# Performance work log

Measured on AMD Instinct MI355X. Metric: run time of the kernel, lower is better.

## Reference

```python
import math
import jax, jax.numpy as jnp
from jax import lax


D_MODEL = 1024
BATCH = 4
SEQ = 4096
DEPTH = 1
DEC_BATCH = 128
DEC_SEQ = 1
PAST_LEN = 8192

HEAD_DIM = 64
MIX_WIDTH = D_MODEL
N_HEADS_A = MIX_WIDTH // 2 // HEAD_DIM
N_HEADS_B = MIX_WIDTH // 2 // HEAD_DIM
N_KV_B = N_HEADS_B // 4
GQA_GROUP = N_HEADS_B // N_KV_B
A_PATTERNS = ((128, 1), (512, 4), (2048, 16))
A_WINDOW_MAX = 2048
B_WINDOW = 128
BLK = 128
D_FF = 2816
NUM_BUCKETS = 32
MAX_DISTANCE = 2048
N_HEADS_TOTAL = N_HEADS_A + N_HEADS_B
ALPHA = (2 * DEPTH) ** 0.25
BETA = (8 * DEPTH) ** -0.25
LN_EPS = 1e-5
NEG = -1e30
SCALE = HEAD_DIM ** -0.5
PROJ_COLS = 3 * N_HEADS_A * HEAD_DIM + N_HEADS_B * HEAD_DIM + 2 * N_KV_B * HEAD_DIM


def t5_bucket(n):
    max_exact = NUM_BUCKETS // 2
    nf = jnp.maximum(n, 1).astype(jnp.float32)
    large = max_exact + (jnp.log(nf / max_exact) / math.log(MAX_DISTANCE / max_exact)
                         * (NUM_BUCKETS - max_exact)).astype(jnp.int32)
    return jnp.where(n < max_exact, n, jnp.minimum(large, NUM_BUCKETS - 1))


def layer_norm(x, g, b):
    xf = x.astype(jnp.float32)
    mu = jnp.mean(xf, -1, keepdims=True)
    var = jnp.mean(jnp.square(xf - mu), -1, keepdims=True)
    return ((xf - mu) * lax.rsqrt(var + LN_EPS) * g + b).astype(x.dtype)


def swiglu(h, wg, wu, wd):
    return (jax.nn.silu(h @ wg) * (h @ wu)) @ wd


def softmax_parts(s, sink):
    m = jnp.max(s, -1, keepdims=True)
    if sink is not None:
        m = jnp.maximum(m, sink)
    p = jnp.exp(s - m)
    den = jnp.sum(p, -1, keepdims=True)
    if sink is not None:
        den = den + jnp.exp(sink - m)
    return p, den, m


def banded_attn(q, k, v, bias_heads, step, win_units, sink):
    N, L, Hk, G, hd = q.shape
    nb = L // BLK
    qb = q.reshape(N, nb, BLK, Hk, G, hd)
    kb = k.reshape(N, nb, BLK, Hk, hd)
    vb = v.reshape(N, nb, BLK, Hk, hd)
    pad = ((0, 0), (1, 0), (0, 0), (0, 0), (0, 0))
    kk = jnp.concatenate([jnp.pad(kb, pad)[:, :-1], kb], axis=2)
    vv = jnp.concatenate([jnp.pad(vb, pad)[:, :-1], vb], axis=2)
    dist = jnp.arange(BLK)[:, None] + BLK - jnp.arange(2 * BLK)[None, :]
    valid = (dist >= 0) & (dist <= win_units)
    bias = bias_heads[t5_bucket(jnp.maximum(dist, 0) * step)].astype(jnp.float32)
    bias = jnp.where(valid[..., None], bias, NEG)
    bias = bias.transpose(2, 0, 1).reshape(Hk, G, BLK, 2 * BLK)
    first = (jnp.arange(nb)[:, None] == 0) & (jnp.arange(2 * BLK)[None, :] < BLK)
    s = jnp.einsum('nbqhgd,nbkhd->nbhgqk', qb, kk).astype(jnp.float32) * SCALE + bias
    s = jnp.where(first[None, :, None, None, None, :], NEG, s)
    sink_b = None if sink is None else sink.astype(jnp.float32).reshape(1, 1, Hk, G, 1, 1)
    p, den, m = softmax_parts(s, sink_b)
    o = jnp.einsum('nbhgqk,nbkhd->nbqhgd', p, vv.astype(jnp.float32))
    o = o / den[..., 0].transpose(0, 1, 4, 2, 3)[..., None]
    lse = (m + jnp.log(den))[..., 0].transpose(0, 1, 4, 2, 3)
    return o.reshape(N, L, Hk, G, hd), lse.reshape(N, L, Hk, G)


def gathered_attn(q, kfull, vfull, base, bias_heads, step, win_units, sink):
    N, T, Hk, G, hd = q.shape
    i = jnp.arange(win_units + 1)
    idx = base + jnp.arange(T)[:, None] - step * i[None, :]
    valid = idx >= 0
    idxc = jnp.maximum(idx, 0)
    kg = kfull[:, idxc]
    vg = vfull[:, idxc]
    bias = bias_heads[t5_bucket(i * step)].astype(jnp.float32).T.reshape(Hk, G, win_units + 1)
    s = jnp.einsum('nthgd,ntkhd->nthgk', q, kg).astype(jnp.float32) * SCALE + bias
    s = jnp.where(valid[None, :, None, None, :], s, NEG)
    sink_b = None if sink is None else sink.astype(jnp.float32).reshape(1, 1, Hk, G, 1)
    p, den, m = softmax_parts(s, sink_b)
    o = jnp.einsum('nthgk,ntkhd->nthgd', p, vg.astype(jnp.float32)) / den
    return o, (m + jnp.log(den))[..., 0]


def split_proj(h, w_in):
    na = N_HEADS_A * HEAD_DIM
    nq = N_HEADS_B * HEAD_DIM
    nkv = N_KV_B * HEAD_DIM
    pre = h.shape[:-1]
    proj = h @ w_in
    qa, ka, va, qb, kb, vb = jnp.split(proj, [na, 2 * na, 3 * na, 3 * na + nq, 3 * na + nq + nkv], axis=-1)
    return (qa.reshape(*pre, N_HEADS_A, HEAD_DIM), ka.reshape(*pre, N_HEADS_A, HEAD_DIM),
            va.reshape(*pre, N_HEADS_A, HEAD_DIM), qb.reshape(*pre, N_KV_B, GQA_GROUP, HEAD_DIM),
            kb.reshape(*pre, N_KV_B, HEAD_DIM), vb.reshape(*pre, N_KV_B, HEAD_DIM))


def merge_branches(outs, lses):
    w = jax.nn.softmax(jnp.stack(lses), axis=0)
    return jnp.einsum('rbsh,rbshd->bshd', w, jnp.stack(outs))


def mixer_prompt(h, w_in, w_out, sinks, rel_bias):
    Bn, S, _ = h.shape
    qa, ka, va, qb, kb, vb = split_proj(h, w_in)
    outs, lses = [], []
    for window, dil in A_PATTERNS:
        L = S // dil
        Lp = -(-L // BLK) * BLK

        def to_res(t):
            t = t.reshape(Bn, L, dil, N_HEADS_A, HEAD_DIM).transpose(0, 2, 1, 3, 4)
            t = t.reshape(Bn * dil, L, N_HEADS_A, HEAD_DIM)
            return jnp.pad(t, ((0, 0), (0, Lp - L), (0, 0), (0, 0)))

        o, lse = banded_attn(to_res(qa)[:, :, :, None, :], to_res(ka), to_res(va),
                             rel_bias[:, :N_HEADS_A], dil, window // dil, None)
        o = o[:, :L, :, 0].reshape(Bn, dil, L, N_HEADS_A, HEAD_DIM).transpose(0, 2, 1, 3, 4)
        lse = lse[:, :L, :, 0].reshape(Bn, dil, L, N_HEADS_A).transpose(0, 2, 1, 3)
        outs.append(o.reshape(Bn, S, N_HEADS_A, HEAD_DIM))
        lses.append(lse.reshape(Bn, S, N_HEADS_A))
    oa = merge_branches(outs, lses)
    ob, _ = banded_attn(qb, kb, vb, rel_bias[:, N_HEADS_A:], 1, B_WINDOW, sinks)
    mixed = jnp.concatenate([oa.reshape(Bn, S, -1), ob.reshape(Bn, S, -1)], -1).astype(h.dtype)
    ra = min(A_WINDOW_MAX, S)
    rb = min(B_WINDOW, S)
    return mixed @ w_out, ka[:, S - ra:], va[:, S - ra:], kb[:, S - rb:], vb[:, S - rb:]


def mixer_sample(h, ca_k, ca_v, cb_k, cb_v, w_in, w_out, sinks, rel_bias):
    Bn, T, _ = h.shape
    qa, ka, va, qb, kb, vb = split_proj(h, w_in)
    kfa = jnp.concatenate([ca_k, ka.astype(ca_k.dtype)], 1)
    vfa = jnp.concatenate([ca_v, va.astype(ca_v.dtype)], 1)
    outs, lses = [], []
    for window, dil in A_PATTERNS:
        o, lse = gathered_attn(qa[:, :, :, None, :], kfa, vfa, ca_k.shape[1],
                               rel_bias[:, :N_HEADS_A], dil, window // dil, None)
        outs.append(o[:, :, :, 0])
        lses.append(lse[:, :, :, 0])
    oa = merge_branches(outs, lses)
    kfb = jnp.concatenate([cb_k, kb.astype(cb_k.dtype)], 1)
    vfb = jnp.concatenate([cb_v, vb.astype(cb_v.dtype)], 1)
    ob, _ = gathered_attn(qb, kfb, vfb, cb_k.shape[1], rel_bias[:, N_HEADS_A:], 1, B_WINDOW, sinks)
    mixed = jnp.concatenate([oa.reshape(Bn, T, -1), ob.reshape(Bn, T, -1)], -1).astype(h.dtype)
    return mixed @ w_out, ka, va, kb, vb


def trunk(x, c, mixer, w_ada, b_ada, ffn1_wg, ffn1_wu, ffn1_wd, ffn2_wg, ffn2_wu, ffn2_wd, ln_g, ln_b):
    ak, av, bk, bv = [], [], [], []
    for l in range(DEPTH):
        mod = (jax.nn.silu(c) @ w_ada[l] + b_ada[l]).reshape(c.shape[0], 9, 1, D_MODEL)
        h = x * (1 + mod[:, 1]) + mod[:, 0]
        x = layer_norm(ALPHA * x + 0.5 * mod[:, 2] * swiglu(h, ffn1_wg[l], ffn1_wu[l], ffn1_wd[l]),
                       ln_g[l, 0], ln_b[l, 0])
        h = x * (1 + mod[:, 4]) + mod[:, 3]
        out, k_a, v_a, k_b, v_b = mixer(l, h)
        x = layer_norm(ALPHA * x + mod[:, 5] * out, ln_g[l, 1], ln_b[l, 1])
        h = x * (1 + mod[:, 7]) + mod[:, 6]
        x = layer_norm(ALPHA * x + 0.5 * mod[:, 8] * swiglu(h, ffn2_wg[l], ffn2_wu[l], ffn2_wd[l]),
                       ln_g[l, 2], ln_b[l, 2])
        ak.append(k_a); av.append(v_a); bk.append(k_b); bv.append(v_b)
    return x, jnp.stack(ak), jnp.stack(av), jnp.stack(bk), jnp.stack(bv)


def setup_inputs(seed: int = 0) -> dict:
    key = jax.random.key(seed)
    ks = jax.random.split(key, 24)

    def nrm(k, shape, s):
        return jax.random.normal(k, shape, jnp.float32) * s

    a_rows = min(A_WINDOW_MAX, PAST_LEN)
    b_rows = min(B_WINDOW, PAST_LEN)
    na = N_HEADS_A * HEAD_DIM
    nq = N_HEADS_B * HEAD_DIM
    nkv = N_KV_B * HEAD_DIM
    col_scale = jnp.concatenate([jnp.ones((2 * na,), jnp.float32), jnp.full((na,), BETA, jnp.float32),
                                 jnp.ones((nq + nkv,), jnp.float32), jnp.full((nkv,), BETA, jnp.float32)])
    return {
        "x_prompt": nrm(ks[0], (BATCH, SEQ, D_MODEL), 1.0),
        "x_sample": nrm(ks[1], (DEC_BATCH, DEC_SEQ, D_MODEL), 1.0),
        "cache_a_k": nrm(ks[2], (DEPTH, DEC_BATCH, a_rows, N_HEADS_A, HEAD_DIM), 1.0),
        "cache_a_v": nrm(ks[3], (DEPTH, DEC_BATCH, a_rows, N_HEADS_A, HEAD_DIM), BETA),
        "cache_b_k": nrm(ks[4], (DEPTH, DEC_BATCH, b_rows, N_KV_B, HEAD_DIM), 1.0),
        "cache_b_v": nrm(ks[5], (DEPTH, DEC_BATCH, b_rows, N_KV_B, HEAD_DIM), BETA),
        "c_prompt": nrm(ks[6], (BATCH, D_MODEL), 1.0),
        "c_sample": nrm(ks[7], (DEC_BATCH, D_MODEL), 1.0),
        "rel_bias": nrm(ks[8], (NUM_BUCKETS, N_HEADS_TOTAL), 0.5),
        "w_ada": nrm(ks[9], (DEPTH, D_MODEL, 9 * D_MODEL), 0.5 * D_MODEL ** -0.5),
        "b_ada": nrm(ks[10], (DEPTH, 9 * D_MODEL), 0.02),
        "ffn1_wg": nrm(ks[11], (DEPTH, D_MODEL, D_FF), D_MODEL ** -0.5),
        "ffn1_wu": nrm(ks[12], (DEPTH, D_MODEL, D_FF), D_MODEL ** -0.5),
        "ffn1_wd": nrm(ks[13], (DEPTH, D_FF, D_MODEL), BETA * D_FF ** -0.5),
        "w_in": nrm(ks[14], (DEPTH, D_MODEL, PROJ_COLS), D_MODEL ** -0.5) * col_scale,
        "w_out": nrm(ks[15], (DEPTH, MIX_WIDTH, D_MODEL), BETA * MIX_WIDTH ** -0.5),
        "sinks": nrm(ks[16], (DEPTH, N_HEADS_B), 0.5),
        "ffn2_wg": nrm(ks[17], (DEPTH, D_MODEL, D_FF), D_MODEL ** -0.5),
        "ffn2_wu": nrm(ks[18], (DEPTH, D_MODEL, D_FF), D_MODEL ** -0.5),
        "ffn2_wd": nrm(ks[19], (DEPTH, D_FF, D_MODEL), BETA * D_FF ** -0.5),
        "ln_g": 1.0 + nrm(ks[20], (DEPTH, 3, D_MODEL), 0.05),
        "ln_b": nrm(ks[21], (DEPTH, 3, D_MODEL), 0.05),
    }


def reference(x_prompt, x_sample, cache_a_k, cache_a_v, cache_b_k, cache_b_v, c_prompt, c_sample,
              rel_bias, w_ada, b_ada, ffn1_wg, ffn1_wu, ffn1_wd, w_in, w_out, sinks,
              ffn2_wg, ffn2_wu, ffn2_wd, ln_g, ln_b):
    def mix_p(l, h):
        return mixer_prompt(h, w_in[l], w_out[l], sinks[l], rel_bias)

    def mix_s(l, h):
        return mixer_sample(h, cache_a_k[l], cache_a_v[l], cache_b_k[l], cache_b_v[l],
# ... rest of the reference not shown
```

## Files before the change

### kernel.hip

```cpp
#include <hip/hip_runtime.h>
#include <cstdio>
#include <cstdint>
#include <cstddef>
namespace pg8 {
#define PG8_LAS __attribute__((address_space(3)))
typedef unsigned short bf16_t;
typedef short bf16x8 __attribute__((ext_vector_type(8)));
typedef float f32x4 __attribute__((ext_vector_type(4)));
typedef unsigned u32x4 __attribute__((ext_vector_type(4)));
constexpr int BM = 256, BK = 64, HALF = 128, HTB = HALF * BK * 2  , STAGE_BYTES = 8 * HTB, NXCD = 8, WGM = 8;

__host__ __device__ __forceinline__ int lds_byte(int r, int c) { const int st = (r >> 4) * 2 + (c >> 5), rr = r & 15, cc = c & 31, ob = rr * 64 + cc * 2; return st * 1024 + (ob ^ (((ob >> 9) & 1) << 5)); }
__host__ __device__ __forceinline__ void stage_rc(int b, int& R, int& C) { const int st = b / 1024, sb = b % 1024, swz = sb ^ (((sb >> 9) & 1) << 5); R = (st >> 1) * 16 + swz / 64; C = (st & 1) * 32 + (swz % 64) / 2; }
__host__ __device__ __forceinline__ int perm32(int rho) { const int n = rho >> 4, i = rho & 15; return 8 * (i >> 2) + 4 * n + (i & 3); }

struct Unit { int pm, pn, k0, nt; };
struct Gemm { const bf16_t* A; const bf16_t* Bt; int M, N, K; int sa, sb; int wid; };
__device__ __forceinline__ int fresh_lane() { int z = 0; asm volatile("" : "+v"(z)); return (int)__builtin_amdgcn_mbcnt_hi(~0u, __builtin_amdgcn_mbcnt_lo(~0u, (unsigned)z)); }
typedef int v4i_t __attribute__((ext_vector_type(4)));
typedef int v8i_t __attribute__((ext_vector_type(8)));
template <bool FP8> struct FragT;
template <> struct FragT<false> {
    struct A { bf16x8 k[2]; };
    static __device__ __forceinline__ void load(A& d, const PG8_LAS unsigned char* p) { d.k[0] = *(const PG8_LAS bf16x8*)p; d.k[1] = *(const PG8_LAS bf16x8*)(p + 1024); }
// ... 23 lines not shown
    __host__ __device__ bool next(int i, Unit& u) const {
        const long L = (long)i * so.G + so.c;
        if (L < so.nwg) return so.next(i, u);
        const int j = (int)(L - so.nwg); if (j >= nsplit) return false;
        u.pm = 64; u.pn = j & 3; u.k0 = (j >> 2) * SL; u.nt = SL; return true;
    }
    __device__ __forceinline__ void a_ready(const Unit&) const {}
    __device__ __forceinline__ void done(const Unit&) const {}
};
__device__ __forceinline__ unsigned cvt_pk_bf16(float lo, float hi) { unsigned r; asm volatile("v_cvt_pk_bf16_f32 %0, %1, %2" : "=v"(r) : "v"(lo), "v"(hi)); return r; }
typedef float f32x2 __attribute__((ext_vector_type(2)));
typedef float f32x2 __attribute__((ext_vector_type(2)));
struct EpiF32 {
    static constexpr bool PERM = false, AFTER_DRAIN = false;
    float* O; int ldc; const float* bias;
    __device__ __forceinline__ void operator()(const f32x4 (&acc)[2][2][4][2], const Unit& u, int wr, int wc, int fr, int fq) const {
        const int row0 = u.pm * BM + wr * 64 + fr, col0 = u.pn * BM + wc * 32 + 4 * fq;
        f32x4 bv[2][2];
#pragma unroll
        for (int bj = 0; bj < 2; ++bj)
#pragma unroll
            for (int n = 0; n < 2; ++n) bv[bj][n] = bias ? *(const f32x4*)(bias + col0 + bj * HALF + n * 16) : (f32x4){0.f, 0.f, 0.f, 0.f};
#pragma unroll
        for (int ai = 0; ai < 2; ++ai)
#pragma unroll
            for (int m = 0; m < 4; ++m) { float* rowp = O + (size_t)(row0 + ai * HALF + m * 16) * ldc + col0;
#pragma unroll
                for (int bj = 0; bj < 2; ++bj)
#pragma unroll
                    for (int n = 0; n < 2; ++n) *(f32x4*)(rowp + bj * HALF + n * 16) = acc[ai][bj][m][n] + bv[bj][n]; }
    }
};
struct EpiF32Z {
    static constexpr bool PERM = false, AFTER_DRAIN = false;
    float* Z; float* SLAB;
    __device__ __forceinline__ void operator()(const f32x4 (&acc)[2][2][4][2], const Unit& u, int wr, int wc, int fr, int fq) const {
        const int col0 = u.pn * BM + wc * 32 + 4 * fq;
        if (u.pm < 64) {
#pragma unroll
            for (int ai = 0; ai < 2; ++ai)
#pragma unroll
                for (int m = 0; m < 4; ++m) { float* rowp = Z + (size_t)(u.pm * BM + wr * 64 + fr + ai * HALF + m * 16) * 1024 + col0;
#pragma unroll
                    for (int bj = 0; bj < 2; ++bj)
#pragma unroll
                        for (int n = 0; n < 2; ++n) *(f32x4*)(rowp + bj * HALF + n * 16) = acc[ai][bj][m][n]; }
        } else {
            float* sl = SLAB + (size_t)(u.k0 / u.nt) * (128 * 1024);
#pragma unroll
            for (int m = 0; m < 4; ++m) { float* rowp = sl + (size_t)(wr * 64 + fr + m * 16) * 1024 + col0;
#pragma unroll
                for (int bj = 0; bj < 2; ++bj)
#pragma unroll
                    for (int n = 0; n < 2; ++n) *(f32x4*)(rowp + bj * HALF + n * 16) = acc[0][bj][m][n]; }
        }
    }
};
__device__ __forceinline__ float silu_mul(float g, float u) { return g * u * __builtin_amdgcn_rcpf(1.0f + __builtin_amdgcn_exp2f(-1.4426950408889634f * g)); }
__device__ __forceinline__ unsigned pk4_fp8(float a, float b, float c, float d) {
    a = __builtin_amdgcn_fmed3f(a, -448.f, 448.f); b = __builtin_amdgcn_fmed3f(b, -448.f, 448.f); c = __builtin_amdgcn_fmed3f(c, -448.f, 448.f); d = __builtin_amdgcn_fmed3f(d, -448.f, 448.f);
    unsigned w = 0u; w = __builtin_amdgcn_cvt_pk_fp8_f32(a, b, w, false); w = __builtin_amdgcn_cvt_pk_fp8_f32(c, d, w, true); return w; }
template <bool F8OUT> struct EpiSwiGLU {
    static constexpr bool PERM = true, AFTER_DRAIN = false;
    bf16_t* O; int ldc;
    __device__ __forceinline__ void operator()(const f32x4 (&acc)[2][2][4][2], const Unit& u, int wr, int wc, int fr, int fq) const {
        const int row0 = u.pm * BM + wr * 64 + fr, col0 = u.pn * HALF + wc * 32 + 8 * fq;
#pragma unroll
        for (int ai = 0; ai < 2; ++ai)
#pragma unroll
            for (int m = 0; m < 4; ++m) { bf16_t* rowp = O + (size_t)(row0 + ai * HALF + m * 16) * ldc + col0;
                const f32x4 g0 = acc[ai][0][m][0], g1 = acc[ai][0][m][1], u0 = acc[ai][1][m][0], u1 = acc[ai][1][m][1];
                if constexpr (F8OUT) { unsigned char* rp8 = (unsigned char*)O + (size_t)(row0 + ai * HALF + m * 16) * ldc + col0; typedef unsigned u32x2v __attribute__((ext_vector_type(2))); u32x2v w;
                    w.x = pk4_fp8(8.f * silu_mul(g0[0], u0[0]), 8.f * silu_mul(g0[1], u0[1]), 8.f * silu_mul(g0[2], u0[2]), 8.f * silu_mul(g0[3], u0[3]));
                    w.y = pk4_fp8(8.f * silu_mul(g1[0], u1[0]), 8.f * silu_mul(g1[1], u1[1]), 8.f * silu_mul(g1[2], u1[2]), 8.f * silu_mul(g1[3], u1[3]));
                    *(u32x2v*)rp8 = w; }
                else { u32x4 w; w.x = cvt_pk_bf16(silu_mul(g0[0], u0[0]), silu_mul(g0[1], u0[1])); w.y = cvt_pk_bf16(silu_mul(g0[2], u0[2]), silu_mul(g0[3], u0[3]));
                w.z = cvt_pk_bf16(silu_mul(g1[0], u1[0]), silu_mul(g1[1], u1[1])); w.w = cvt_pk_bf16(silu_mul(g1[2], u1[2]), silu_mul(g1[3], u1[3]));
                *(u32x4*)rowp = w; } }
    }
};
struct EpiQKV {
    static constexpr bool PERM = true, AFTER_DRAIN = false;
    bf16_t* O;
    float* sq;
    float *pak, *pav, *pbk, *pbv, *sak, *sav, *sbk, *sbv;
    float qscale;
    __device__ __forceinline__ void operator()(const f32x4 (&acc)[2][2][4][2], const Unit& u, int wr, int wc, int fr, int fq) const {
// ... 285 lines not shown
    const int c = lane & 7;
#pragma unroll
    for (int j = 0; j < 4; ++j) { const int n = (lane >> 3) + 8 * j; const LAS float* s = scr + (8 * c) * 33 + n;
        if constexpr (F8) { v2u o; o.x = pg8::pk4_fp8(s[0 * 33] * wscale, s[1 * 33] * wscale, s[2 * 33] * wscale, s[3 * 33] * wscale); o.y = pg8::pk4_fp8(s[4 * 33] * wscale, s[5 * 33] * wscale, s[6 * 33] * wscale, s[7 * 33] * wscale);
            *(GAS v2u*)((unsigned char*)WT + (size_t)(drow0 + n) * K + k0 + 8 * c) = o; }
        else { v4u o; o.x = pk2(s[0 * 33], s[1 * 33]); o.y = pk2(s[2 * 33], s[3 * 33]); o.z = pk2(s[4 * 33], s[5 * 33]); o.w = pk2(s[6 * 33], s[7 * 33]);
        *(GAS v4u*)(WT + (size_t)(drow0 + n) * K + k0 + 8 * c) = o; } }
    LDS_WAIT(); asm volatile("" ::: "memory");
}
template <bool GU, bool F8>
__device__ __forceinline__ bool p0_matrix(int& r, const float* W, int K, int N, bf16* WT, int half, float wscale, LAS float* scr, int lane) {
    const int nblk = N / 32, items = (K / 64) * nblk;
    if (r >= items) { r -= items; return false; }
    const int kb = r / nblk, nb = r % nblk, n0 = 32 * nb;
    const int drow0 = GU ? (256 * (n0 >> 7) + (n0 & 127) + half * 128) : n0;
    p0_transpose_item<F8>(W, K, N, WT, 64 * kb, n0, drow0, wscale, scr, lane);
    return true;
}
__device__ __forceinline__ int seq_of_row(int row) { return row < MP ? (row >> 12) : (4 + row - MP); }

typedef float f32x2_t __attribute__((ext_vector_type(2))); typedef __bf16 bf16x2_t __attribute__((ext_vector_type(2)));
__device__ __forceinline__ unsigned cvtpk(float lo, float hi) { f32x2_t v = {lo, hi}; bf16x2_t b = __builtin_convertvector(v, bf16x2_t); return __builtin_bit_cast(unsigned, b); }
#define PACK8(X, S) __builtin_bit_cast(bf16x8, (v4u){cvtpk((X)[8 * (S) + 0], (X)[8 * (S) + 1]), cvtpk((X)[8 * (S) + 2], (X)[8 * (S) + 3]), cvtpk((X)[8 * (S) + 4], (X)[8 * (S) + 5]), cvtpk((X)[8 * (S) + 6], (X)[8 * (S) + 7])})
__device__ __forceinline__ int t5_bucket(int n) {
    if (n < 16) return n;
    int b = 16;
    b += (n >= 22); b += (n >= 30); b += (n >= 40); b += (n >= 54); b += (n >= 73); b += (n >= 99); b += (n >= 134); b += (n >= 182);
    b += (n >= 246); b += (n >= 332); b += (n >= 450); b += (n >= 609); b += (n >= 825); b += (n >= 1117); b += (n >= 1513);
    return b;
}
__device__ __forceinline__ void band_task(const bf16* Qb, const bf16* Kb, const bf16* Vb, size_t stride, int j0, const LAS float* tab, bool has_sink, float sink2,
                                          f32x16 (&o)[2], float& lse2) {
    const int lane = pg8::fresh_lane(), q = lane & 31, hi = lane >> 5;
    bf16x8 qf[4];
    { const bf16* qrow = Qb + (size_t)(j0 + q) * stride + 8 * hi;
#pragma unroll
      for (int d0 = 0; d0 < 4; ++d0) qf[d0] = *(const bf16x8*)(qrow + 16 * d0); }
    const int pr = (q & ~12) | ((q & 4) << 1) | ((q & 8) >> 1);
    const int tb = 8 * hi - q + 31;
    f32x16 s[5];
#pragma unroll
    for (int kt = 0; kt < 5; ++kt) {
        int jj = j0 - 128 + 32 * kt + pr; jj = jj < 0 ? 0 : jj;
        const bf16* krow = Kb + (size_t)jj * stride + 8 * hi;
        bf16x8 kf[4];
#pragma unroll
        for (int d0 = 0; d0 < 4; ++d0) kf[d0] = *(const bf16x8*)(krow + 16 * d0);
        f32x16 c;
#pragma unroll
        for (int r = 0; r < 16; ++r) c[r] = tab[tb + 32 * kt + 16 * (r >> 3) + (r & 7)];
#pragma unroll
        for (int d0 = 0; d0 < 4; ++d0) c = __builtin_amdgcn_mfma_f32_32x32x16_bf16(kf[d0], qf[d0], c, 0, 0, 0);
        if (j0 < 128) {
#pragma unroll
            for (int r = 0; r < 16; ++r) { const int jr = j0 - 128 + 32 * kt + 16 * (r >> 3) + 8 * hi + (r & 7); if (jr < 0) c[r] = NEGV; }
        }
        s[kt] = c;
    }
    float m = s[0][0];
#pragma unroll
    for (int kt = 0; kt < 5; ++kt)
#pragma unroll
        for (int r = 0; r < 16; ++r) m = fmaxf(m, s[kt][r]);
    m = fmaxf(m, __shfl_xor(m, 32));
    if (has_sink) m = fmaxf(m, sink2);
    float den = 0.f;
#pragma unroll
    for (int kt = 0; kt < 5; ++kt)
#pragma unroll
        for (int r = 0; r < 16; ++r) { const float p = __builtin_amdgcn_exp2f(s[kt][r] - m); s[kt][r] = p; den += p; }
    den += __shfl_xor(den, 32);
    if (has_sink) den += __builtin_amdgcn_exp2f(sink2 - m);
    bf16x8 I0, I1;
#pragma unroll
    for (int j = 0; j < 8; ++j) { const bool on = (((q >> 3) & 1) == hi) && ((q & 7) == j);
        I0[j] = (on && (q >> 4) == 0) ? (short)0x3F80 : (short)0; I1[j] = (on && (q >> 4) == 1) ? (short)0x3F80 : (short)0; }
    o[0] = (f32x16){}; o[1] = (f32x16){};
#pragma unroll
    for (int kt = 0; kt < 5; ++kt) {
        int jj = j0 - 128 + 32 * kt + pr; jj = jj < 0 ? 0 : jj;
        const bf16* vrow = Vb + (size_t)jj * stride + 8 * hi;
        bf16x8 vf[4];
#pragma unroll
        for (int d0 = 0; d0 < 4; ++d0) vf[d0] = *(const bf16x8*)(vrow + 16 * d0);
        f32x16 X0 = (f32x16){}, X1 = (f32x16){};
        X0 = __builtin_amdgcn_mfma_f32_32x32x16_bf16(vf[0], I0, X0, 0, 0, 0); X0 = __builtin_amdgcn_mfma_f32_32x32x16_bf16(vf[1], I1, X0, 0, 0, 0);
        X1 = __builtin_amdgcn_mfma_f32_32x32x16_bf16(vf[2], I0, X1, 0, 0, 0); X1 = __builtin_amdgcn_mfma_f32_32x32x16_bf16(vf[3], I1, X1, 0, 0, 0);
        { const bf16x8 pa = PACK8(s[kt], 0); o[0] = __builtin_amdgcn_mfma_f32_32x32x16_bf16(PACK8(X0, 0), pa, o[0], 0, 0, 0); o[1] = __builtin_amdgcn_mfma_f32_32x32x16_bf16(PACK8(X1, 0), pa, o[1], 0, 0, 0); }
        { const bf16x8 pa = PACK8(s[kt], 1); o[0] = __builtin_amdgcn_mfma_f32_32x32x16_bf16(PACK8(X0, 1), pa, o[0], 0, 0, 0); o[1] = __builtin_amdgcn_mfma_f32_32x32x16_bf16(PACK8(X1, 1), pa, o[1], 0, 0, 0); }
    }
    const float inv = 1.0f / den;
#pragma unroll
    for (int r = 0; r < 16; ++r) { o[0][r] *= inv; o[1][r] *= inv; }
    lse2 = m + __builtin_log2f(den);
}
__device__ __forceinline__ void sample_task(bool isB, int n, int h, const float* sq, const float* rel_bias, const float* sinks,
                                            const float* cache_k, const float* cache_v, const float* own_k, const float* own_v, bf16* mix, LAS float* pbuf) {
    const int lane = pg8::fresh_lane();
    f32x4 qv[16];
    { const f32x4* qp = (const f32x4*)(sq + (size_t)n * 1024 + (isB ? 512 : 0) + h * 64);
#pragma unroll
      for (int i = 0; i < 16; ++i) qv[i] = qp[i]; }
    const int nvis = isB ? 129 : 321, npass = isB ? 3 : 6;
    const int rowstride = isB ? 128 : 512, nrows = isB ? 128 : 2048, hcol = isB ? (h >> 2) * 64 : h * 64;
    const float* ck = cache_k + (size_t)n * nrows * rowstride + hcol;
    const float* cv = cache_v + (size_t)n * nrows * rowstride + hcol;
    const float* ok = own_k + (size_t)n * rowstride + hcol;
    const float* ov = own_v + (size_t)n * rowstride + hcol;
    const int bcol = isB ? 8 + h : h;
    float lmax = NEGV;
#pragma unroll 1
    for (int pass = 0; pass < npass; ++pass) {
        const int v = pass * 64 + lane; const bool valid = v < nvis;
        int dl = isB ? v : (v < 129 ? v : (v < 225 ? 128 + 4 * (v - 128) : 512 + 16 * (v - 224)));
        if (!valid) dl = 0;
        const f32x4* kp = (const f32x4*)(dl == 0 ? ok : ck + (size_t)(nrows - dl) * rowstride);
        float dot = 0.f;
#pragma unroll
        for (int i = 0; i < 16; ++i) { const f32x4 kk = kp[i]; dot += (kk[0] * qv[i][0] + kk[1] * qv[i][1]) + (kk[2] * qv[i][2] + kk[3] * qv[i][3]); }
        float lm = 0.f;
        if (!isB) { const int mult = (dl <= 128 ? 1 : 0) + ((dl <= 512 && (dl & 3) == 0) ? 1 : 0) + ((dl & 15) == 0 ? 1 : 0); lm = mult == 3 ? 1.5849625007211562f : (mult == 2 ? 1.0f : 0.f); }
        float s = dot + rel_bias[t5_bucket(dl) * 16 + bcol] * LOG2E + lm;
        s = valid ? s : NEGV;
        pbuf[v] = s; lmax = fmaxf(lmax, s);
    }
    float m = wave_max(lmax);
    const float sink2 = isB ? sinks[h] * LOG2E : NEGV;
    if (isB) m = fmaxf(m, sink2);
    float den = 0.f;
    LDS_WAIT(); asm volatile("" ::: "memory");
#pragma unroll 1
    for (int pass = 0; pass < npass; ++pass) { const int v = pass * 64 + lane; const float p = __builtin_amdgcn_exp2f(pbuf[v] - m); den += p; pbuf[v] = p; }
    den = wave_sum(den);
    if (isB) den += __builtin_amdgcn_exp2f(sink2 - m);
    LDS_WAIT(); asm volatile("" ::: "memory");
    const int dch = lane & 15, g = lane >> 4;
    f32x4 acc = (f32x4){0.f, 0.f, 0.f, 0.f};
    const int nit = (nvis + 3) >> 2;
#pragma unroll 8
    for (int it = 0; it < nit; ++it) {
        const int v = 4 * it + g;
        if (v < nvis) {
            const int dl = isB ? v : (v < 129 ? v : (v < 225 ? 128 + 4 * (v - 128) : 512 + 16 * (v - 224)));
            const float* vp = dl == 0 ? ov : cv + (size_t)(nrows - dl) * rowstride;
            const f32x4 val = *(const f32x4*)(vp + 4 * dch);
            acc += val * pbuf[v];
        }
    }
#pragma unroll
    for (int e = 0; e < 4; ++e) { float t = acc[e]; t += __shfl_xor(t, 16); t += __shfl_xor(t, 32); acc[e] = t; }
    LDS_WAIT(); asm volatile("" ::: "memory");
    if (g == 0) { const float inv = 1.0f / den; v2u w; w.x = pk2(acc[0] * inv, acc[1] * inv); w.y = pk2(acc[2] * inv, acc[3] * inv);
        *(v2u*)(mix + (size_t)(MP + n) * D + (isB ? 512 : 0) + h * 64 + 4 * dch) = w; }
}

template <int HMODE  , int NSLAB>
__device__ __forceinline__ void ln_rows(const Frame& F, const float* xp, const float* xs, const float* Z, const float* SLAB, const float* MOD, int gc, float gs, const float* lng, const float* lnb,
                                        float* outp, bf16* Hout, int shc, int scc) {
    const int gw = F.vcu * NWAVES + F.wave, NGW = F.G * NWAVES;
    for (int row = gw; row < M_REAL; row += NGW) {
        const int seq = seq_of_row(row);
        const f32x4* xr = (const f32x4*)(row < MP ? xp + (size_t)row * D : xs + (size_t)(row - MP) * D) + F.lane;
        const f32x4* mr = (const f32x4*)(MOD + (size_t)seq * NMOD) + F.lane;
        f32x4 a[4]; float s = 0.f;
        if (row < MP) {
            const f32x4* zr = (const f32x4*)(Z + (size_t)row * D) + F.lane;
#pragma unroll
            for (int j = 0; j < 4; ++j) a[j] = zr[64 * j];
        } else {
            const f32x4* zr = (const f32x4*)(SLAB + (size_t)(row - MP) * D) + F.lane;
            f32x4 t[NSLAB][4];
#pragma unroll
            for (int sl = 0; sl < NSLAB; ++sl)
#pragma unroll
                for (int j = 0; j < 4; ++j) t[sl][j] = zr[(size_t)sl * (128 * 256) + 64 * j];
#pragma unroll
            for (int j = 0; j < 4; ++j) { a[j] = t[0][j];
#pragma unroll
                for (int sl = 1; sl < NSLAB; ++sl) a[j] += t[sl][j]; }
        }
#pragma unroll
        for (int j = 0; j < 4; ++j) { a[j] = xr[64 * j] * ALPHA + (mr[gc * 256 + 64 * j] * gs) * a[j]; s += (a[j][0] + a[j][1]) + (a[j][2] + a[j][3]); }
        const float mean = wave_sum(s) * (1.f / D); float s2 = 0.f;
#pragma unroll
        for (int j = 0; j < 4; ++j) { a[j] = a[j] - mean; s2 += (a[j][0] * a[j][0] + a[j][1] * a[j][1]) + (a[j][2] * a[j][2] + a[j][3] * a[j][3]); }
        const float rstd = 1.f / sqrtf(wave_sum(s2) * (1.f / D) + LN_EPS);
        f32x4* orow = (f32x4*)(outp + (size_t)row * D) + F.lane;
        v2u* hrow = (v2u*)(Hout + (size_t)row * D) + F.lane; unsigned* hrow8 = (unsigned*)((unsigned char*)Hout + (size_t)row * D) + F.lane;
#pragma unroll
        for (int j = 0; j < 4; ++j) { const f32x4 o = a[j] * rstd * ((const f32x4*)lng)[F.lane + 64 * j] + ((const f32x4*)lnb)[F.lane + 64 * j];
            orow[64 * j] = o;
            if (HMODE != 0) { const f32x4 hh = o * (mr[scc * 256 + 64 * j] + 1.0f) + mr[shc * 256 + 64 * j];
                if (HMODE == 2) hrow8[64 * j] = pg8::pk4_fp8(hh[0], hh[1], hh[2], hh[3]);
                else { v2u w; w.x = pk2(hh[0], hh[1]); w.y = pk2(hh[2], hh[3]); hrow[64 * j] = w; } } }
    }
}

__global__ void __launch_bounds__(NWAVES * 64, 2) mega_fwd(Args args) {
    extern __shared__ __attribute__((aligned(16))) unsigned char lds[];
    Frame F;
    F.lds = (LAS unsigned char*)lds;
// ... 75 lines not shown
#pragma unroll
                    for (int e = 0; e < 4; ++e) sv[e] = c[e] * __builtin_amdgcn_rcpf(1.0f + __builtin_amdgcn_exp2f(-LOG2E * c[e]));
                    w.x = pk2(sv[0], sv[1]); w.y = pk2(sv[2], sv[3]); }
                orow[64 * j] = w; }
        }
        for (int r = gw; r < 256; r += NGW) {
            bf16* base = (r < 128 ? H : MIX) + (size_t)(M_REAL + (r & 127)) * D;
            v4u zz = (v4u){0u, 0u, 0u, 0u}; ((v4u*)base)[F.lane] = zz; ((v4u*)base)[F.lane + 64] = zz;
        }
    }
    xcd_barrier(bar);
    REFRESH();
    {
        pg8::Gemm g{AMOD, WADA, 256, NMOD, D, 0, 0, F.wave}; pg8::StaticOrder S; S.init(256, NMOD, D, F.G, (int)blockIdx.x);
        pg8::EpiF32 E{MOD, NMOD, b_ada};
        pg8::gemm_phase<pg8::EpiF32, pg8::StaticOrder, true, true>(F.lds + RING_OFF, g, S, E);
    }
    xcd_barrier(bar);
    REFRESH();
    for (int row = gw; row < M_REAL; row += NGW) {
        const int seq = seq_of_row(row);
        const f32x4* xr = (const f32x4*)(row < MP ? x_prompt + (size_t)row * D : x_sample + (size_t)(row - MP) * D) + F.lane;
        const f32x4* mr = (const f32x4*)(MOD + (size_t)seq * NMOD) + F.lane;
        v2u* hrow = (v2u*)(H + (size_t)row * D) + F.lane; unsigned* hrow8 = (unsigned*)((unsigned char*)H + (size_t)row * D) + F.lane;
#pragma unroll
        for (int j = 0; j < 4; ++j) { const f32x4 hh = xr[64 * j] * (mr[256 + 64 * j] + 1.0f) + mr[64 * j];
            if (FP8_UP) hrow8[64 * j] = pg8::pk4_fp8(hh[0], hh[1], hh[2], hh[3]);
            else { v2u w; w.x = pk2(hh[0], hh[1]); w.y = pk2(hh[2], hh[3]); hrow[64 * j] = w; } }
    }
    xcd_barrier(bar);
    REFRESH();
    {
        constexpr int KU = FP8_UP ? D / 2 : D;
        pg8::Gemm g{H, WGU1, M_PAD, 2 * DFF, KU, 0x7f7f7f7f, 0x79797979, F.wave}; pg8::StaticOrder S; S.init(M_PAD, 2 * DFF, KU, F.G, (int)blockIdx.x);
        pg8::EpiSwiGLU<FP8_DOWN> E{ACT, DFF};
        pg8::gemm_phase<pg8::EpiSwiGLU<FP8_DOWN>, pg8::StaticOrder, true, true, FP8_UP>(F.lds + RING_OFF, g, S, E);
    }
    xcd_barrier(bar);
    REFRESH();
    {
        constexpr int KD = FP8_DOWN ? DFF / 2 : DFF;
        pg8::Gemm g{ACT, WD1, M_PAD, D, KD, 0x7c7c7c7c, 0x78787878, F.wave}; pg8::TailSplitOrder S; S.init(KD, FP8_DOWN ? 2 : 4, F.G, (int)blockIdx.x);
        pg8::EpiF32Z E{Z, SLAB};
        pg8::gemm_phase<pg8::EpiF32Z, pg8::TailSplitOrder, true, true, FP8_DOWN>(F.lds + RING_OFF, g, S, E);
    }
    xcd_barrier(bar);
    REFRESH();
    ln_rows<1, 11>(F, x_prompt, x_sample, Z, SLAB, MOD, 2, 0.5f, ln_g, ln_b, X1, H, 3, 4);
    xcd_barrier(bar);
    REFRESH();
    {
        pg8::Gemm g{H, WIN, M_PAD, NPROJ, D, 0, 0, F.wave}; pg8::StaticOrder S; S.init(M_PAD, NPROJ, D, F.G, (int)blockIdx.x);
        pg8::EpiQKV E{QKV, SQ, o_pak, o_pav, o_pbk, o_pbv, o_sak, o_sav, o_sbk, o_sbv, QSCALE};
        pg8::gemm_phase<pg8::EpiQKV, pg8::StaticOrder, true, true>(F.lds + RING_OFF, g, S, E);
    }
    xcd_barrier(bar);
    REFRESH();
    {
        LAS float* tabs = (LAS float*)(F.lds + RING_OFF);
        for (int idx = F.tid; idx < 4 * 8 * 192; idx += NWAVES * 64) {
            const int type = idx / 1536, h = (idx / 192) & 7, i = idx % 192, dist = 159 - i;
            float v = NEGV;
            if (dist >= 0 && dist <= 128) { const int dil = type == 1 ? 4 : (type == 2 ? 16 : 1); v = rel_bias[t5_bucket(dist * dil) * 16 + (type == 3 ? 8 + h : h)] * LOG2E; }
            tabs[idx] = v;
        }
        __syncthreads();
        LAS float* pbuf = (LAS float*)(F.lds + RING_OFF + 32768 + F.wave * 2048);
#ifndef NO_SAMPLE
        for (int st = gw; st < 2 * NS * 8; st += NGW) {
            const bool isB = st >= NS * 8; const int r = isB ? st - NS * 8 : st, n = r >> 3, h = r & 7;
            sample_task(isB, n, h, SQ, rel_bias, sinks, isB ? cache_b_k : cache_a_k, isB ? cache_b_v : cache_a_v, isB ? o_sbk : o_sak, isB ? o_sbv : o_sav, MIX, pbuf);
        }
#endif
#ifndef NO_BAND
        for (int task = gw; task < 4 * 4096; task += NGW) {
            const int type = task >> 12, rem = task & 4095, h = rem & 7, x = rem >> 3, b = x >> 7, y = x & 127;
            const int dil = type == 1 ? 4 : (type == 2 ? 16 : 1);
            const int per = 128 / dil, rc = y / per, qblk = y % per, j0 = 32 * qblk;
            const size_t stride = (size_t)dil * NPROJ;
            const bf16* base = QKV + (size_t)(b * SEQ + rc) * NPROJ;
            const bf16 *Qb, *Kb, *Vb;
            if (type < 3) { Qb = base + h * 64; Kb = base + 512 + h * 64; Vb = base + 1024 + h * 64; }
            else { Qb = base + 1536 + h * 64; Kb = base + 2048 + (h >> 2) * 64; Vb = base + 2176 + (h >> 2) * 64; }
            f32x16 o[2]; float lse2;
            band_task(Qb, Kb, Vb, stride, j0, tabs + (type * 8 + h) * 192, type == 3, type == 3 ? sinks[h] * LOG2E : 0.f, o, lse2);
            const int q = F.lane & 31, hi = F.lane >> 5;
            const int token = b * SEQ + rc + dil * (j0 + q);
            bf16* dst = type < 3 ? OA + ((size_t)type * MP + token) * 512 + h * 64 : MIX + (size_t)token * D + 512 + h * 64;
#pragma unroll
            for (int nb = 0; nb < 2; ++nb)
#pragma unroll
                for (int g4 = 0; g4 < 4; ++g4) { v2u w; w.x = cvtpk(o[nb][4 * g4 + 0], o[nb][4 * g4 + 1]); w.y = cvtpk(o[nb][4 * g4 + 2], o[nb][4 * g4 + 3]);
                    *(v2u*)(dst + 32 * nb + 8 * g4 + 4 * hi) = w; }
            if (type < 3 && hi == 0) LSE[((size_t)type * MP + token) * 8 + h] = lse2;
        }
#endif
    }
    xcd_barrier(bar);
    REFRESH();
    for (int token = gw; token < MP; token += NGW) {
        const int h = F.lane >> 3;
        float l0 = LSE[((size_t)0 * MP + token) * 8 + h], l1 = LSE[((size_t)1 * MP + token) * 8 + h], l2 = LSE[((size_t)2 * MP + token) * 8 + h];
        const float mx = fmaxf(l0, fmaxf(l1, l2));
        float w0 = __builtin_amdgcn_exp2f(l0 - mx), w1 = __builtin_amdgcn_exp2f(l1 - mx), w2 = __builtin_amdgcn_exp2f(l2 - mx);
        const float inv = 1.0f / (w0 + w1 + w2); w0 *= inv; w1 *= inv; w2 *= inv;
        const v4u a0 = ((const v4u*)(OA + ((size_t)0 * MP + token) * 512))[F.lane], a1 = ((const v4u*)(OA + ((size_t)1 * MP + token) * 512))[F.lane], a2 = ((const v4u*)(OA + ((size_t)2 * MP + token) * 512))[F.lane];
        v4u w;
#pragma unroll
        for (int e = 0; e < 4; ++e) {
            const float lo = w0 * bf2f((unsigned short)(a0[e] & 0xffffu)) + w1 * bf2f((unsigned short)(a1[e] & 0xffffu)) + w2 * bf2f((unsigned short)(a2[e] & 0xffffu));
            const float hi_ = w0 * bf2f((unsigned short)(a0[e] >> 16)) + w1 * bf2f((unsigned short)(a1[e] >> 16)) + w2 * bf2f((unsigned short)(a2[e] >> 16));
            w[e] = pk2(lo, hi_);
        }
        ((v4u*)(MIX + (size_t)token * D))[F.lane] = w;
    }
    xcd_barrier(bar);
    REFRESH();
    {
        pg8::Gemm g{MIX, WOUT, M_PAD, D, D, 0, 0, F.wave}; pg8::TailSplitOrder S; S.init(D, 4, F.G, (int)blockIdx.x);
        pg8::EpiF32Z E{Z, SLAB};
        pg8::gemm_phase<pg8::EpiF32Z, pg8::TailSplitOrder, true, true>(F.lds + RING_OFF, g, S, E);
    }
    xcd_barrier(bar);
    REFRESH();
    ln_rows<(FP8_UP ? 2 : 1), 4>(F, X1, X1 + (size_t)MP * D, Z, SLAB, MOD, 5, 1.0f, ln_g + D, ln_b + D, X2, H, 6, 7);
    xcd_barrier(bar);
    REFRESH();
    {
        constexpr int KU = FP8_UP ? D / 2 : D;
        pg8::Gemm g{H, WGU2, M_PAD, 2 * DFF, KU, 0x7f7f7f7f, 0x79797979, F.wave}; pg8::StaticOrder S; S.init(M_PAD, 2 * DFF, KU, F.G, (int)blockIdx.x);
        pg8::EpiSwiGLU<FP8_DOWN> E{ACT, DFF};
        pg8::gemm_phase<pg8::EpiSwiGLU<FP8_DOWN>, pg8::StaticOrder, true, true, FP8_UP>(F.lds + RING_OFF, g, S, E);
    }
    xcd_barrier(bar);
    REFRESH();
    {
        constexpr int KD = FP8_DOWN ? DFF / 2 : DFF;
        pg8::Gemm g{ACT, WD2, M_PAD, D, KD, 0x7c7c7c7c, 0x78787878, F.wave}; pg8::TailSplitOrder S; S.init(KD, FP8_DOWN ? 2 : 4, F.G, (int)blockIdx.x);
        pg8::EpiF32Z E{Z, SLAB};
        pg8::gemm_phase<pg8::EpiF32Z, pg8::TailSplitOrder, true, true, FP8_DOWN>(F.lds + RING_OFF, g, S, E);
    }
    xcd_barrier(bar);
    REFRESH();
    ln_rows<0, 11>(F, X2, X2 + (size_t)MP * D, Z, SLAB, MOD, 8, 0.5f, ln_g + 2 * D, ln_b + 2 * D, OUTP, nullptr, 0, 0);
#ifdef PROBE_SCALE9
    if (blockIdx.x == 0) { for (int i = F.tid; i < 16384; i += NWAVES * 64) o_sbv[i] *= 1.05f; }
#endif
}

#undef IN_
#undef x_prompt
#undef x_sample
#undef cache_a_k
#undef cache_a_v
#undef cache_b_k
#undef cache_b_v
#undef c_prompt
#undef c_sample
#undef rel_bias
#undef w_ada
#undef b_ada
#undef sinks
#undef ln_g
#undef ln_b
#undef OUTP
#undef o_pak
#undef o_pav
#undef o_pbk
#undef o_pbv
#undef o_sak
#undef o_sav
// ... 42 lines not shown
```

Before: 971.6 us.

## Store GEMM residual as bf16, prefetch band K/V, interleave sample and band work

The F32Z GEMM epilogue now writes its main output as packed bf16 with a permuted column layout, halving residual traffic read back by the LayerNorm rows; the LN reader converts bf16 to float. band_task now issues all K loads up front and V loads before softmax so the loads overlap the compute. The attention phase is split so half the waves start on sample tasks and half on band tasks, with reordered task indexing to improve locality. It also raises unroll factors in the sample loops and changes the FP8 scale constants of the FFN GEMMs. Storing the residual in bf16 and changing the FP8 scales alter numerics, and the extra prefetched registers raise register pressure.

```diff
diff --git a/kernel.hip b/kernel.hip
--- a/kernel.hip
+++ b/kernel.hip
@@ -79,27 +79,25 @@
     }
 };
 struct EpiF32Z {
-    static constexpr bool PERM = false, AFTER_DRAIN = false;
+    static constexpr bool PERM = true, AFTER_DRAIN = false;
     float* Z; float* SLAB;
     __device__ __forceinline__ void operator()(const f32x4 (&acc)[2][2][4][2], const Unit& u, int wr, int wc, int fr, int fq) const {
-        const int col0 = u.pn * BM + wc * 32 + 4 * fq;
+        const int col0 = u.pn * BM + wc * 32 + 8 * fq;
         if (u.pm < 64) {
 #pragma unroll
             for (int ai = 0; ai < 2; ++ai)
 #pragma unroll
-                for (int m = 0; m < 4; ++m) { float* rowp = Z + (size_t)(u.pm * BM + wr * 64 + fr + ai * HALF + m * 16) * 1024 + col0;
-#pragma unroll
-                    for (int bj = 0; bj < 2; ++bj)
-#pragma unroll
-                        for (int n = 0; n < 2; ++n) *(f32x4*)(rowp + bj * HALF + n * 16) = acc[ai][bj][m][n]; }
+                for (int m = 0; m < 4; ++m) { bf16_t* rowp = (bf16_t*)Z + (size_t)(u.pm * BM + wr * 64 + fr + ai * HALF + m * 16) * 1024 + col0;
+#pragma unroll
+                    for (int bj = 0; bj < 2; ++bj) { const f32x4 v0 = acc[ai][bj][m][0], v1 = acc[ai][bj][m][1];
+                        u32x4 w; w.x = cvt_pk_bf16(v0[0], v0[1]); w.y = cvt_pk_bf16(v0[2], v0[3]); w.z = cvt_pk_bf16(v1[0], v1[1]); w.w = cvt_pk_bf16(v1[2], v1[3]);
+                        *(u32x4*)(rowp + bj * HALF) = w; } }
         } else {
             float* sl = SLAB + (size_t)(u.k0 / u.nt) * (128 * 1024);
 #pragma unroll
             for (int m = 0; m < 4; ++m) { float* rowp = sl + (size_t)(wr * 64 + fr + m * 16) * 1024 + col0;
 #pragma unroll
-                for (int bj = 0; bj < 2; ++bj)
-#pragma unroll
-                    for (int n = 0; n < 2; ++n) *(f32x4*)(rowp + bj * HALF + n * 16) = acc[0][bj][m][n]; }
+                for (int bj = 0; bj < 2; ++bj) { *(f32x4*)(rowp + bj * HALF) = acc[0][bj][m][0]; *(f32x4*)(rowp + bj * HALF + 4) = acc[0][bj][m][1]; } }
         }
     }
 };
@@ -451,30 +449,40 @@
 __device__ __forceinline__ void band_task(const bf16* Qb, const bf16* Kb, const bf16* Vb, size_t stride, int j0, const LAS float* tab, bool has_sink, float sink2,
                                           f32x16 (&o)[2], float& lse2) {
     const int lane = pg8::fresh_lane(), q = lane & 31, hi = lane >> 5;
-    bf16x8 qf[4];
-    { const bf16* qrow = Qb + (size_t)(j0 + q) * stride + 8 * hi;
-#pragma unroll
-      for (int d0 = 0; d0 < 4; ++d0) qf[d0] = *(const bf16x8*)(qrow + 16 * d0); }
     const int pr = (q & ~12) | ((q & 4) << 1) | ((q & 8) >> 1);
     const int tb = 8 * hi - q + 31;
-    f32x16 s[5];
+    bf16x8 qf[4], kf[5][4];
+    { const bf16* qrow = Qb + (size_t)(j0 + q) * stride + 8 * hi;
+#pragma unroll
+      for (int d0 = 0; d0 < 4; ++d0) qf[d0] = *(const bf16x8*)(qrow + 16 * d0); }
 #pragma unroll
     for (int kt = 0; kt < 5; ++kt) {
         int jj = j0 - 128 + 32 * kt + pr; jj = jj < 0 ? 0 : jj;
         const bf16* krow = Kb + (size_t)jj * stride + 8 * hi;
-        bf16x8 kf[4];
-#pragma unroll
-        for (int d0 = 0; d0 < 4; ++d0) kf[d0] = *(const bf16x8*)(krow + 16 * d0);
+#pragma unroll
+        for (int d0 = 0; d0 < 4; ++d0) kf[kt][d0] = *(const bf16x8*)(krow + 16 * d0);
+    }
+    f32x16 s[5];
+#pragma unroll
+    for (int kt = 0; kt < 5; ++kt) {
         f32x16 c;
 #pragma unroll
         for (int r = 0; r < 16; ++r) c[r] = tab[tb + 32 * kt + 16 * (r >> 3) + (r & 7)];
 #pragma unroll
-        for (int d0 = 0; d0 < 4; ++d0) c = __builtin_amdgcn_mfma_f32_32x32x16_bf16(kf[d0], qf[d0], c, 0, 0, 0);
+        for (int d0 = 0; d0 < 4; ++d0) c = __builtin_amdgcn_mfma_f32_32x32x16_bf16(kf[kt][d0], qf[d0], c, 0, 0, 0);
         if (j0 < 128) {
 #pragma unroll
             for (int r = 0; r < 16; ++r) { const int jr = j0 - 128 + 32 * kt + 16 * (r >> 3) + 8 * hi + (r & 7); if (jr < 0) c[r] = NEGV; }
         }
         s[kt] = c;
+    }
+    bf16x8 vf[5][4];
+#pragma unroll
+    for (int kt = 0; kt < 5; ++kt) {
+        int jj = j0 - 128 + 32 * kt + pr; jj = jj < 0 ? 0 : jj;
+        const bf16* vrow = Vb + (size_t)jj * stride + 8 * hi;
+#pragma unroll
+        for (int d0 = 0; d0 < 4; ++d0) vf[kt][d0] = *(const bf16x8*)(vrow + 16 * d0);
     }
     float m = s[0][0];
 #pragma unroll
@@ -497,14 +505,9 @@
     o[0] = (f32x16){}; o[1] = (f32x16){};
 #pragma unroll
     for (int kt = 0; kt < 5; ++kt) {
-        int jj = j0 - 128 + 32 * kt + pr; jj = jj < 0 ? 0 : jj;
-        const bf16* vrow = Vb + (size_t)jj * stride + 8 * hi;
-        bf16x8 vf[4];
-#pragma unroll
-        for (int d0 = 0; d0 < 4; ++d0) vf[d0] = *(const bf16x8*)(vrow + 16 * d0);
         f32x16 X0 = (f32x16){}, X1 = (f32x16){};
-        X0 = __builtin_amdgcn_mfma_f32_32x32x16_bf16(vf[0], I0, X0, 0, 0, 0); X0 = __builtin_amdgcn_mfma_f32_32x32x16_bf16(vf[1], I1, X0, 0, 0, 0);
-        X1 = __builtin_amdgcn_mfma_f32_32x32x16_bf16(vf[2], I0, X1, 0, 0, 0); X1 = __builtin_amdgcn_mfma_f32_32x32x16_bf16(vf[3], I1, X1, 0, 0, 0);
+        X0 = __builtin_amdgcn_mfma_f32_32x32x16_bf16(vf[kt][0], I0, X0, 0, 0, 0); X0 = __builtin_amdgcn_mfma_f32_32x32x16_bf16(vf[kt][1], I1, X0, 0, 0, 0);
+        X1 = __builtin_amdgcn_mfma_f32_32x32x16_bf16(vf[kt][2], I0, X1, 0, 0, 0); X1 = __builtin_amdgcn_mfma_f32_32x32x16_bf16(vf[kt][3], I1, X1, 0, 0, 0);
         { const bf16x8 pa = PACK8(s[kt], 0); o[0] = __builtin_amdgcn_mfma_f32_32x32x16_bf16(PACK8(X0, 0), pa, o[0], 0, 0, 0); o[1] = __builtin_amdgcn_mfma_f32_32x32x16_bf16(PACK8(X1, 0), pa, o[1], 0, 0, 0); }
         { const bf16x8 pa = PACK8(s[kt], 1); o[0] = __builtin_amdgcn_mfma_f32_32x32x16_bf16(PACK8(X0, 1), pa, o[0], 0, 0, 0); o[1] = __builtin_amdgcn_mfma_f32_32x32x16_bf16(PACK8(X1, 1), pa, o[1], 0, 0, 0); }
     }
@@ -528,7 +531,7 @@
     const float* ov = own_v + (size_t)n * rowstride + hcol;
     const int bcol = isB ? 8 + h : h;
     float lmax = NEGV;
-#pragma unroll 1
+#pragma unroll 2
     for (int pass = 0; pass < npass; ++pass) {
         const int v = pass * 64 + lane; const bool valid = v < nvis;
         int dl = isB ? v : (v < 129 ? v : (v < 225 ? 128 + 4 * (v - 128) : 512 + 16 * (v - 224)));
@@ -556,7 +559,7 @@
     const int dch = lane & 15, g = lane >> 4;
     f32x4 acc = (f32x4){0.f, 0.f, 0.f, 0.f};
     const int nit = (nvis + 3) >> 2;
-#pragma unroll 8
+#pragma unroll 16
     for (int it = 0; it < nit; ++it) {
         const int v = 4 * it + g;
         if (v < nvis) {
@@ -583,9 +586,9 @@
         const f32x4* mr = (const f32x4*)(MOD + (size_t)seq * NMOD) + F.lane;
         f32x4 a[4]; float s = 0.f;
         if (row < MP) {
-            const f32x4* zr = (const f32x4*)(Z + (size_t)row * D) + F.lane;
-#pragma unroll
-            for (int j = 0; j < 4; ++j) a[j] = zr[64 * j];
+            const v2u* zr = (const v2u*)((const bf16*)Z + (size_t)row * D) + F.lane;
+#pragma unroll
+            for (int j = 0; j < 4; ++j) { const v2u z2 = zr[64 * j]; a[j] = (f32x4){bf2f((unsigned short)(z2.x & 0xffffu)), bf2f((unsigned short)(z2.x >> 16)), bf2f((unsigned short)(z2.y & 0xffffu)), bf2f((unsigned short)(z2.y >> 16))}; }
         } else {
             const f32x4* zr = (const f32x4*)(SLAB + (size_t)(row - MP) * D) + F.lane;
             f32x4 t[NSLAB][4];
@@ -727,7 +730,7 @@
     REFRESH();
     {
         constexpr int KU = FP8_UP ? D / 2 : D;
-        pg8::Gemm g{H, WGU1, M_PAD, 2 * DFF, KU, 0x7f7f7f7f, 0x79797979, F.wave}; pg8::StaticOrder S; S.init(M_PAD, 2 * DFF, KU, F.G, (int)blockIdx.x);
+        pg8::Gemm g{H, WGU1, M_PAD, 2 * DFF, KU, 0x7c7c7c7c, 0x7c7c7c7c, F.wave}; pg8::StaticOrder S; S.init(M_PAD, 2 * DFF, KU, F.G, (int)blockIdx.x);
         pg8::EpiSwiGLU<FP8_DOWN> E{ACT, DFF};
         pg8::gemm_phase<pg8::EpiSwiGLU<FP8_DOWN>, pg8::StaticOrder, true, true, FP8_UP>(F.lds + RING_OFF, g, S, E);
     }
@@ -735,7 +738,7 @@
     REFRESH();
     {
         constexpr int KD = FP8_DOWN ? DFF / 2 : DFF;
-        pg8::Gemm g{ACT, WD1, M_PAD, D, KD, 0x7c7c7c7c, 0x78787878, F.wave}; pg8::TailSplitOrder S; S.init(KD, FP8_DOWN ? 2 : 4, F.G, (int)blockIdx.x);
+        pg8::Gemm g{ACT, WD1, M_PAD, D, KD, 0x7a7a7a7a, 0x7a7a7a7a, F.wave}; pg8::TailSplitOrder S; S.init(KD, FP8_DOWN ? 2 : 4, F.G, (int)blockIdx.x);
         pg8::EpiF32Z E{Z, SLAB};
         pg8::gemm_phase<pg8::EpiF32Z, pg8::TailSplitOrder, true, true, FP8_DOWN>(F.lds + RING_OFF, g, S, E);
     }
@@ -761,35 +764,43 @@
         }
         __syncthreads();
         LAS float* pbuf = (LAS float*)(F.lds + RING_OFF + 32768 + F.wave * 2048);
-#ifndef NO_SAMPLE
-        for (int st = gw; st < 2 * NS * 8; st += NGW) {
-            const bool isB = st >= NS * 8; const int r = isB ? st - NS * 8 : st, n = r >> 3, h = r & 7;
-            sample_task(isB, n, h, SQ, rel_bias, sinks, isB ? cache_b_k : cache_a_k, isB ? cache_b_v : cache_a_v, isB ? o_sbk : o_sak, isB ? o_sbv : o_sav, MIX, pbuf);
-        }
+#ifndef ATT_PARTS
+#define ATT_PARTS 2
 #endif
-#ifndef NO_BAND
-        for (int task = gw; task < 4 * 4096; task += NGW) {
-            const int type = task >> 12, rem = task & 4095, h = rem & 7, x = rem >> 3, b = x >> 7, y = x & 127;
-            const int dil = type == 1 ? 4 : (type == 2 ? 16 : 1);
-            const int per = 128 / dil, rc = y / per, qblk = y % per, j0 = 32 * qblk;
-            const size_t stride = (size_t)dil * NPROJ;
-            const bf16* base = QKV + (size_t)(b * SEQ + rc) * NPROJ;
-            const bf16 *Qb, *Kb, *Vb;
-            if (type < 3) { Qb = base + h * 64; Kb = base + 512 + h * 64; Vb = base + 1024 + h * 64; }
-            else { Qb = base + 1536 + h * 64; Kb = base + 2048 + (h >> 2) * 64; Vb = base + 2176 + (h >> 2) * 64; }
-            f32x16 o[2]; float lse2;
-            band_task(Qb, Kb, Vb, stride, j0, tabs + (type * 8 + h) * 192, type == 3, type == 3 ? sinks[h] * LOG2E : 0.f, o, lse2);
-            const int q = F.lane & 31, hi = F.lane >> 5;
-            const int token = b * SEQ + rc + dil * (j0 + q);
-            bf16* dst = type < 3 ? OA + ((size_t)type * MP + token) * 512 + h * 64 : MIX + (size_t)token * D + 512 + h * 64;
-#pragma unroll
-            for (int nb = 0; nb < 2; ++nb)
-#pragma unroll
-                for (int g4 = 0; g4 < 4; ++g4) { v2u w; w.x = cvtpk(o[nb][4 * g4 + 0], o[nb][4 * g4 + 1]); w.y = cvtpk(o[nb][4 * g4 + 2], o[nb][4 * g4 + 3]);
-                    *(v2u*)(dst + 32 * nb + 8 * g4 + 4 * hi) = w; }
-            if (type < 3 && hi == 0) LSE[((size_t)type * MP + token) * 8 + h] = lse2;
-        }
+#ifndef ATT_EXTRA_SAMPLE
+#define ATT_EXTRA_SAMPLE false
 #endif
+        for (int part = 0; part < ATT_PARTS; ++part) {
+            const bool do_sample = part < 2 ? ((part == 0) == (F.wave < 4)) : ATT_EXTRA_SAMPLE;
+            if (do_sample) {
+                for (int st = gw; st < 2 * NS * 8; st += NGW) {
+                    const bool isB = (st & 1) != 0; const int r = st >> 1, n = r >> 3, h = r & 7;
+                    sample_task(isB, n, h, SQ, rel_bias, sinks, isB ? cache_b_k : cache_a_k, isB ? cache_b_v : cache_a_v, isB ? o_sbk : o_sak, isB ? o_sbv : o_sav, MIX, pbuf);
+                }
+            } else {
+                for (int task = gw; task < 4 * 4096; task += NGW) {
+                    const int type = task >> 12, rem = task & 4095, w8 = rem & 7, grp = rem >> 3, h = grp & 7, x2 = grp >> 3, b = x2 >> 4, y2 = x2 & 15;
+                    const int dil = type == 1 ? 4 : (type == 2 ? 16 : 1);
+                    const int gpc = 16 / dil, rc = y2 / gpc, qblk = (y2 % gpc) * 8 + w8, j0 = 32 * qblk;
+                    const size_t stride = (size_t)dil * NPROJ;
+                    const bf16* base = QKV + (size_t)(b * SEQ + rc) * NPROJ;
+                    const bf16 *Qb, *Kb, *Vb;
+                    if (type < 3) { Qb = base + h * 64; Kb = base + 512 + h * 64; Vb = base + 1024 + h * 64; }
+                    else { Qb = base + 1536 + h * 64; Kb = base + 2048 + (h >> 2) * 64; Vb = base + 2176 + (h >> 2) * 64; }
+                    f32x16 o[2]; float lse2;
+                    band_task(Qb, Kb, Vb, stride, j0, tabs + (type * 8 + h) * 192, type == 3, type == 3 ? sinks[h] * LOG2E : 0.f, o, lse2);
+                    const int q = F.lane & 31, hi = F.lane >> 5;
+                    const int token = b * SEQ + rc + dil * (j0 + q);
+                    bf16* dst = type < 3 ? OA + ((size_t)type * MP + token) * 512 + h * 64 : MIX + (size_t)token * D + 512 + h * 64;
+#pragma unroll
+                    for (int nb = 0; nb < 2; ++nb)
+#pragma unroll
+                        for (int g4 = 0; g4 < 4; ++g4) { v2u w; w.x = cvtpk(o[nb][4 * g4 + 0], o[nb][4 * g4 + 1]); w.y = cvtpk(o[nb][4 * g4 + 2], o[nb][4 * g4 + 3]);
+                            *(v2u*)(dst + 32 * nb + 8 * g4 + 4 * hi) = w; }
+                    if (type < 3 && hi == 0) LSE[((size_t)type * MP + token) * 8 + h] = lse2;
+                }
+            }
+        }
     }
     xcd_barrier(bar);
     REFRESH();
@@ -823,7 +834,7 @@
     REFRESH();
     {
         constexpr int KU = FP8_UP ? D / 2 : D;
-        pg8::Gemm g{H, WGU2, M_PAD, 2 * DFF, KU, 0x7f7f7f7f, 0x79797979, F.wave}; pg8::StaticOrder S; S.init(M_PAD, 2 * DFF, KU, F.G, (int)blockIdx.x);
+        pg8::Gemm g{H, WGU2, M_PAD, 2 * DFF, KU, 0x7c7c7c7c, 0x7c7c7c7c, F.wave}; pg8::StaticOrder S; S.init(M_PAD, 2 * DFF, KU, F.G, (int)blockIdx.x);
         pg8::EpiSwiGLU<FP8_DOWN> E{ACT, DFF};
         pg8::gemm_phase<pg8::EpiSwiGLU<FP8_DOWN>, pg8::StaticOrder, true, true, FP8_UP>(F.lds + RING_OFF, g, S, E);
     }
@@ -831,7 +842,7 @@
     REFRESH();
     {
         constexpr int KD = FP8_DOWN ? DFF / 2 : DFF;
-        pg8::Gemm g{ACT, WD2, M_PAD, D, KD, 0x7c7c7c7c, 0x78787878, F.wave}; pg8::TailSplitOrder S; S.init(KD, FP8_DOWN ? 2 : 4, F.G, (int)blockIdx.x);
+        pg8::Gemm g{ACT, WD2, M_PAD, D, KD, 0x7a7a7a7a, 0x7a7a7a7a, F.wave}; pg8::TailSplitOrder S; S.init(KD, FP8_DOWN ? 2 : 4, F.G, (int)blockIdx.x);
         pg8::EpiF32Z E{Z, SLAB};
         pg8::gemm_phase<pg8::EpiF32Z, pg8::TailSplitOrder, true, true, FP8_DOWN>(F.lds + RING_OFF, g, S, E);
     }
```

Result: faster. 927.3 us (-4.6%).
